# Performance work log

Measured on AMD Instinct MI355X. Metric: run time of the kernel, lower is better.

Reference implementation:

```python
import math
import jax, jax.numpy as jnp
from jax import lax

D_MODEL = 1024
BATCH = 2
SEQ = 8192
DEPTH = 4


N_EVEN = (DEPTH + 1) // 2
N_ODD = DEPTH // 2
N_MEM = 256
RMS_EPS = 1e-6

D_POOL = D_MODEL // 2
POOL_WINDOWS = (2, 4, 8, 16)
N_POOL_GROUPS = len(POOL_WINDOWS)
POOL_GROUP_DIM = D_POOL // N_POOL_GROUPS
D_CONV = D_MODEL // 2
CONV_WIDTH = 3
EVEN_IN = D_POOL + 3 * D_CONV
EVEN_MIX = D_POOL + D_CONV

D_S5 = D_MODEL // 2
S5_GROUP_DIM = 16
S5_GROUPS = D_S5 // S5_GROUP_DIM
S5_STATE = 64
S5_DT_MIN = 1e-3
S5_DT_MAX = 1e-1
D_HYENA = D_MODEL // 2
HYENA_ORDER = 2
HYENA_BANDS = 16
HYENA_EMB = 2 * HYENA_BANDS + 1
HYENA_FFN = 64
HYENA_TARGET = 1e-2
HYENA_SHORT_DECAY_PCT = 0.3
HYENA_LONG_DECAY_PCT = 1.5
ODD_IN = D_S5 + (HYENA_ORDER + 1) * D_HYENA
ODD_MIX = D_S5 + D_HYENA

XA_HEADS = 4
XA_HEAD_DIM = D_MODEL // XA_HEADS
D_FF = 4 * D_MODEL


def rms_norm(x, g):
    xf = x.astype(jnp.float32)
    y = xf * lax.rsqrt(jnp.mean(xf * xf, axis=-1, keepdims=True) + RMS_EPS)
    return (y * g.astype(jnp.float32)).astype(x.dtype)


def centred_conv3(u, w):
    up = jnp.pad(u, ((0, 0), (1, 1), (0, 0)))
    return w[0] * up[:, :-2] + w[1] * up[:, 1:-1] + w[2] * up[:, 2:]


def centred_window_mean(u, window):
    L = u.shape[1]
    h = window // 2
    uf = u.astype(jnp.float32)
    cs = jnp.cumsum(jnp.pad(uf, ((0, 0), (h + 1, h), (0, 0))), axis=1)
    s = cs[:, window:window + L] - cs[:, :L]
    t = jnp.arange(L)
    cnt = (jnp.minimum(t + h, L) - jnp.maximum(t - h, 0)).astype(jnp.float32)
    return (s / cnt[None, :, None]).astype(u.dtype)


def pool_mixer(u, w_group, scale):
    B, L, _ = u.shape
    ug = u.reshape(B, L, N_POOL_GROUPS, POOL_GROUP_DIM)
    pooled = jnp.stack([centred_window_mean(ug[:, :, g], win) for g, win in enumerate(POOL_WINDOWS)], axis=2) - ug
    y = jnp.einsum('blgc,gcd->blgd', pooled, w_group).reshape(B, L, D_POOL)
    return y * scale


def short_conv_mixer(b_gate, c_gate, h, conv_w):
    return b_gate * centred_conv3(c_gate * h, conv_w)


def _linear_recurrence(e1, e2):
    a1, b1 = e1
    a2, b2 = e2
    return a1 * a2, a2 * b1 + b2


def s5_mixer(u, lam_re, lam_im, log_dt, b_re, b_im, c_re, c_im, d_skip, w_glu):
    B, L, _ = u.shape
    f32 = jnp.float32
    uf = u.astype(f32)
    lam = lax.complex(jnp.minimum(lam_re.astype(f32), -1e-4), lam_im.astype(f32))
    dt = jnp.exp(log_dt.astype(f32))[..., None]
    lam_bar = jnp.exp(lam * dt)
    coef = (lam_bar - 1.0) / lam
    b_mat = lax.complex(b_re.astype(f32), b_im.astype(f32))
    c_mat = lax.complex(c_re.astype(f32), c_im.astype(f32))
    ug = uf.reshape(B, L, S5_GROUPS, S5_GROUP_DIM).astype(jnp.complex64)
    bu = jnp.einsum('blgh,gnh->blgn', ug, b_mat)
    ys = []
    for direction in range(2):
        a = jnp.broadcast_to(lam_bar[direction], bu.shape)
        _, states = lax.associative_scan(_linear_recurrence, (a, coef[direction] * bu), reverse=(direction == 1), axis=1)
        ys.append(jnp.einsum('blgn,ghn->blgh', states, c_mat[direction]).real)
    y = (ys[0] + ys[1]).reshape(B, L, D_S5) + d_skip.astype(f32) * uf
    g = jax.nn.gelu(y)
    out = g * jax.nn.sigmoid(g @ w_glu.astype(f32))
    return out.astype(u.dtype)


def hyena_filters(L, w1, b1, w2, b2, w3, freq):
    f32 = jnp.float32
    t_norm = jnp.linspace(0.0, 1.0, L, dtype=f32)[:, None]
    bands = jnp.linspace(1e-4, HYENA_BANDS - 1, HYENA_BANDS, dtype=f32)[None, :]
    ang = (2.0 * math.pi / L) * jnp.arange(L, dtype=f32)[:, None] * bands
    z = jnp.concatenate([t_norm, jnp.cos(ang), -jnp.sin(ang)], axis=-1)
    fr = freq.astype(f32)
    h = jnp.sin(fr * (z @ w1.astype(f32) + b1.astype(f32)))
    h = jnp.sin(fr * (h @ w2.astype(f32) + b2.astype(f32)))
    h = (h @ w3.astype(f32)).reshape(L, HYENA_ORDER, 2, D_HYENA)
    deltas = jnp.abs(jnp.linspace(math.log(HYENA_TARGET) / HYENA_LONG_DECAY_PCT, math.log(HYENA_TARGET) / HYENA_SHORT_DECAY_PCT, D_HYENA, dtype=f32))
    h = h * jnp.exp(-t_norm * deltas)[:, None, None, :]
    h = h / (jnp.sum(jnp.abs(h), axis=(0, 2), keepdims=True) + 1e-6)
    fwd = h[:, :, 0]
    bwd = h[:, :, 1]
    k = jnp.concatenate([fwd[:1] + bwd[:1], fwd[1:], jnp.zeros_like(fwd[:1]), bwd[:0:-1]], axis=0)
    return jnp.fft.rfft(k, n=2 * L, axis=0)


def fft_long_conv(u, k_f, bias):
    L = u.shape[1]
    uf = u.astype(jnp.float32)
    y = jnp.fft.irfft(jnp.fft.rfft(uf, n=2 * L, axis=1) * k_f[None], n=2 * L, axis=1)[:, :L]
    return (y + uf * bias.astype(jnp.float32)).astype(u.dtype)


def hyena_mixer(p, short_w, short_b, w1, b1, w2, b2, w3, freq, bias):
    L = p.shape[1]
    p = centred_conv3(p, short_w) + short_b
    g_out, g_mid, v = jnp.split(p, 3, axis=-1)
    k_f = hyena_filters(L, w1, b1, w2, b2, w3, freq)
    z = g_mid * fft_long_conv(v, k_f[:, 0], bias[0])
    return g_out * fft_long_conv(z, k_f[:, 1], bias[1])


def memory_cross_attention(xn, memn, wq, wk, wv, wo):
    B, L, _ = xn.shape
    q = (xn @ wq).reshape(B, L, XA_HEADS, XA_HEAD_DIM)
    k = (memn @ wk).reshape(B, -1, XA_HEADS, XA_HEAD_DIM)
    v = (memn @ wv).reshape(B, -1, XA_HEADS, XA_HEAD_DIM)
    s = jnp.einsum('blhd,bmhd->bhlm', q, k).astype(jnp.float32) * (XA_HEAD_DIM ** -0.5)
    pr = jax.nn.softmax(s, axis=-1).astype(v.dtype)
    o = jnp.einsum('bhlm,bmhd->blhd', pr, v).reshape(B, L, D_MODEL)
    return o @ wo


def squared_relu_mlp(xn, w1, w2):
    h = jax.nn.relu(xn @ w1)
    return (h * h) @ w2


def setup_inputs(seed: int = 0) -> dict:
    key = jax.random.key(seed)
    keys = iter(jax.random.split(key, 48))
    f32 = jnp.float32

    def normal(shape, scale):
        return scale * jax.random.normal(next(keys), shape, f32)

    def gain(shape):
        return 1.0 + normal(shape, 0.05)

    x = normal((BATCH, SEQ, D_MODEL), 1.0)
    mem = normal((BATCH, N_MEM, D_MODEL), 1.0)
    norm_mix = gain((DEPTH, 2, D_MODEL))
    norm_xattn = gain((DEPTH, 2, D_MODEL))
    norm_mem = gain((DEPTH, D_MODEL))
    norm_mlp = gain((DEPTH, 2, D_MODEL))
    xa_wq = normal((DEPTH, D_MODEL, D_MODEL), D_MODEL ** -0.5)
    xa_wk = normal((DEPTH, D_MODEL, D_MODEL), D_MODEL ** -0.5)
    xa_wv = normal((DEPTH, D_MODEL, D_MODEL), D_MODEL ** -0.5)
    xa_wo = normal((DEPTH, D_MODEL, D_MODEL), D_MODEL ** -0.5)
    mlp_w1 = normal((DEPTH, D_MODEL, D_FF), D_MODEL ** -0.5)
    mlp_w2 = normal((DEPTH, D_FF, D_MODEL), D_FF ** -0.5)
    ev_w_in = normal((N_EVEN, D_MODEL, EVEN_IN), D_MODEL ** -0.5)
    ev_pool_w = normal((N_EVEN, N_POOL_GROUPS, POOL_GROUP_DIM, POOL_GROUP_DIM), POOL_GROUP_DIM ** -0.5)
    ev_pool_scale = gain((N_EVEN, D_POOL))
    ev_conv_w = normal((N_EVEN, CONV_WIDTH, D_CONV), CONV_WIDTH ** -0.5)
    ev_w_out = normal((N_EVEN, EVEN_MIX, D_MODEL), EVEN_MIX ** -0.5)
    od_w_in = normal((N_ODD, D_MODEL, ODD_IN), D_MODEL ** -0.5)
    od_s5_lambda_re = -0.5 + normal((N_ODD, 2, S5_GROUPS, S5_STATE), 0.01)
    od_s5_lambda_im = math.pi * jnp.arange(S5_STATE, dtype=f32) + normal((N_ODD, 2, S5_GROUPS, S5_STATE), 0.01)
    od_s5_log_dt = jax.random.uniform(next(keys), (N_ODD, 2, S5_GROUPS), f32, math.log(S5_DT_MIN), math.log(S5_DT_MAX))
    od_s5_b_re = normal((N_ODD, S5_GROUPS, S5_STATE, S5_GROUP_DIM), (2 * S5_GROUP_DIM) ** -0.5)
    od_s5_b_im = normal((N_ODD, S5_GROUPS, S5_STATE, S5_GROUP_DIM), (2 * S5_GROUP_DIM) ** -0.5)
    od_s5_c_re = normal((N_ODD, 2, S5_GROUPS, S5_GROUP_DIM, S5_STATE), (2 * S5_STATE) ** -0.5)
    od_s5_c_im = normal((N_ODD, 2, S5_GROUPS, S5_GROUP_DIM, S5_STATE), (2 * S5_STATE) ** -0.5)
    od_s5_d = normal((N_ODD, D_S5), 1.0)
    od_s5_w_glu = normal((N_ODD, D_S5, D_S5), D_S5 ** -0.5)
    od_hy_short_w = normal((N_ODD, CONV_WIDTH, (HYENA_ORDER + 1) * D_HYENA), CONV_WIDTH ** -0.5)
    od_hy_short_b = normal((N_ODD, (HYENA_ORDER + 1) * D_HYENA), 0.02)
    od_hy_w1 = normal((N_ODD, HYENA_EMB, HYENA_FFN), HYENA_EMB ** -0.5)
    od_hy_b1 = normal((N_ODD, HYENA_FFN), 0.1)
    od_hy_w2 = normal((N_ODD, HYENA_FFN, HYENA_FFN), HYENA_FFN ** -0.5)
    od_hy_b2 = normal((N_ODD, HYENA_FFN), 0.1)
    od_hy_w3 = normal((N_ODD, HYENA_FFN, HYENA_ORDER * 2 * D_HYENA), HYENA_FFN ** -0.5)
    od_hy_freq = gain((N_ODD, HYENA_FFN))
    od_hy_bias = normal((N_ODD, HYENA_ORDER, D_HYENA), 1.0)
    od_w_out = normal((N_ODD, ODD_MIX, D_MODEL), ODD_MIX ** -0.5)
    return {
        'x': x, 'mem': mem,
        'norm_mix': norm_mix, 'norm_xattn': norm_xattn, 'norm_mem': norm_mem, 'norm_mlp': norm_mlp,
        'xa_wq': xa_wq, 'xa_wk': xa_wk, 'xa_wv': xa_wv, 'xa_wo': xa_wo,
        'mlp_w1': mlp_w1, 'mlp_w2': mlp_w2,
        'ev_w_in': ev_w_in, 'ev_pool_w': ev_pool_w, 'ev_pool_scale': ev_pool_scale,
        'ev_conv_w': ev_conv_w, 'ev_w_out': ev_w_out,
        'od_w_in': od_w_in, 'od_s5_lambda_re': od_s5_lambda_re, 'od_s5_lambda_im': od_s5_lambda_im,
        'od_s5_log_dt': od_s5_log_dt, 'od_s5_b_re': od_s5_b_re, 'od_s5_b_im': od_s5_b_im,
        'od_s5_c_re': od_s5_c_re, 'od_s5_c_im': od_s5_c_im, 'od_s5_d': od_s5_d, 'od_s5_w_glu': od_s5_w_glu,
        'od_hy_short_w': od_hy_short_w, 'od_hy_short_b': od_hy_short_b,
        'od_hy_w1': od_hy_w1, 'od_hy_b1': od_hy_b1, 'od_hy_w2': od_hy_w2, 'od_hy_b2': od_hy_b2,
        'od_hy_w3': od_hy_w3, 'od_hy_freq': od_hy_freq, 'od_hy_bias': od_hy_bias,
        'od_w_out': od_w_out,
    }


def reference(x, mem, norm_mix, norm_xattn, norm_mem, norm_mlp, xa_wq, xa_wk, xa_wv, xa_wo, mlp_w1, mlp_w2, ev_w_in, ev_pool_w, ev_pool_scale, ev_conv_w, ev_w_out, od_w_in, od_s5_lambda_re, od_s5_lambda_im, od_s5_log_dt, od_s5_b_re, od_s5_b_im, od_s5_c_re, od_s5_c_im, od_s5_d, od_s5_w_glu, od_hy_short_w, od_hy_short_b, od_hy_w1, od_hy_b1, od_hy_w2, od_hy_b2, od_hy_w3, od_hy_freq, od_hy_bias, od_w_out):
    for i in range(DEPTH):
        j = i // 2
        h = rms_norm(x, norm_mix[i, 0])
# ... rest of the reference not shown
```

## Files before the change

### kernel.hip

```cpp
#include <hip/hip_runtime.h>
#include <hip/hip_cooperative_groups.h>
#include <cstdio>
#include <cstdint>
namespace cg = cooperative_groups;

namespace pg8 {
#define PG8_LAS __attribute__((address_space(3)))
typedef unsigned short bf16_t;
typedef short bf16x8 __attribute__((ext_vector_type(8)));
typedef float f32x4 __attribute__((ext_vector_type(4)));
typedef unsigned u32x4 __attribute__((ext_vector_type(4)));
constexpr int BM = 256, BK = 64, HALF = 128, HTB = HALF * BK * 2  , STAGE_BYTES = 8 * HTB, NXCD = 8, WGM = 8;

__host__ __device__ __forceinline__ int lds_byte(int r, int c) { const int st = (r >> 4) * 2 + (c >> 5), rr = r & 15, cc = c & 31, ob = rr * 64 + cc * 2; return st * 1024 + (ob ^ (((ob >> 9) & 1) << 5)); }
__host__ __device__ __forceinline__ void stage_rc(int b, int& R, int& C) { const int st = b / 1024, sb = b % 1024, swz = sb ^ (((sb >> 9) & 1) << 5); R = (st >> 1) * 16 + swz / 64; C = (st & 1) * 32 + (swz % 64) / 2; }
__host__ __device__ __forceinline__ int perm32(int rho) { const int n = rho >> 4, i = rho & 15; return 8 * (i >> 2) + 4 * n + (i & 3); }

struct Unit { int pm, pn; const char* a; const char* b; };
struct Gemm { int K, lda, ldb; };

struct Sched {
    int nM, nN, nwg, G, c; const char* A; const char* Bt; size_t sa_m, sa_n, sb_n, sb_b;
    __device__ __forceinline__ bool next(int i, Unit& u) const {
        const long L = (long)i * G + c; if (L >= nwg) return false;
        int wgid = (int)L; { const int q = nwg / NXCD, r = nwg % NXCD, xcd = wgid % NXCD, off = wgid / NXCD; wgid = (xcd < r ? xcd * (q + 1) : r * (q + 1) + (xcd - r) * q) + off; }
        const int nig = WGM * nN, gid = wgid / nig, fm = gid * WGM, gsz = (nM - fm) < WGM ? (nM - fm) : WGM;
        u.pm = fm + ((wgid % nig) % gsz); u.pn = (wgid % nig) / gsz;
        u.a = A + (size_t)u.pm * sa_m + (size_t)u.pn * sa_n; u.b = Bt + (size_t)u.pn * sb_n + (size_t)(u.pm >> 5) * sb_b; return true;
    }
    __device__ __forceinline__ void a_ready(const Unit&) const {}
    __device__ __forceinline__ void done(const Unit&) const {}
};

__device__ __forceinline__ unsigned cvt_pk_bf16(float lo, float hi) { unsigned r; asm volatile("v_cvt_pk_bf16_f32 %0, %1, %2" : "=v"(r) : "v"(lo), "v"(hi)); return r; }
__device__ __forceinline__ float bfl(unsigned w) { return __uint_as_float(w << 16); }
__device__ __forceinline__ float bfh(unsigned w) { return __uint_as_float(w & 0xffff0000u); }

enum { EP_BF16 = 0, EP_RELU2 = 1, EP_F32S = 2, EP_ODDIN = 3, EP_VT = 4, EP_GLU = 5 };
struct EpiRT {
    static constexpr bool PERM = true, AFTER_DRAIN = false;
    int mode; void* O; void* O2; const void* aux; int ldc; float scale;
    __device__ __forceinline__ void operator()(const f32x4 (&acc)[2][2][4][2], const Unit& u, int wr, int wc, int fr, int fq) const {
#pragma unroll
        for (int ai = 0; ai < 2; ++ai)
#pragma unroll
            for (int m = 0; m < 4; ++m) {
                const int row = u.pm * BM + ai * HALF + wr * 64 + m * 16 + fr;
#pragma unroll
                for (int bj = 0; bj < 2; ++bj) {
                    const int col = u.pn * BM + bj * HALF + wc * 32 + 8 * fq;
                    f32x4 v0 = acc[ai][bj][m][0], v1 = acc[ai][bj][m][1];
                    if (mode == EP_BF16) {
                        u32x4 w; w.x = cvt_pk_bf16(v0[0], v0[1]); w.y = cvt_pk_bf16(v0[2], v0[3]); w.z = cvt_pk_bf16(v1[0], v1[1]); w.w = cvt_pk_bf16(v1[2], v1[3]);
                        *(u32x4*)((bf16_t*)O + (size_t)row * ldc + col) = w;
                    } else if (mode == EP_RELU2) {
#pragma unroll
                        for (int e = 0; e < 4; ++e) { float a = fmaxf(v0[e], 0.f), b = fmaxf(v1[e], 0.f); v0[e] = a * a; v1[e] = b * b; }
                        u32x4 w; w.x = cvt_pk_bf16(v0[0], v0[1]); w.y = cvt_pk_bf16(v0[2], v0[3]); w.z = cvt_pk_bf16(v1[0], v1[1]); w.w = cvt_pk_bf16(v1[2], v1[3]);
                        *(u32x4*)((bf16_t*)O + (size_t)row * ldc + col) = w;
                    } else if (mode == EP_F32S) {
                        float* o = (float*)O + (size_t)row * ldc + col;
                        *(f32x4*)o = v0 * scale; *(f32x4*)(o + 4) = v1 * scale;
                    } else if (mode == EP_ODDIN) {
                        if (col < 512) {
                            u32x4 w; w.x = cvt_pk_bf16(v0[0], v0[1]); w.y = cvt_pk_bf16(v0[2], v0[3]); w.z = cvt_pk_bf16(v1[0], v1[1]); w.w = cvt_pk_bf16(v1[2], v1[3]);
                            *(u32x4*)((bf16_t*)O + (size_t)row * 512 + col) = w;
                        } else {
                            bf16_t* pt = (bf16_t*)O2 + (size_t)(col - 512) * 16384 + row;
#pragma unroll
                            for (int e = 0; e < 4; ++e) { pt[(size_t)e * 16384] = (bf16_t)(cvt_pk_bf16(v0[e], 0.f) & 0xffffu); pt[(size_t)(e + 4) * 16384] = (bf16_t)(cvt_pk_bf16(v1[e], 0.f) & 0xffffu); }
                        }
                    } else if (mode == EP_VT) {
                        bf16_t* vt = (bf16_t*)O + ((size_t)(row >> 8) * 1024 + col) * 256 + (row & 255);
#pragma unroll
                        for (int e = 0; e < 4; ++e) { vt[(size_t)e * 256] = (bf16_t)(cvt_pk_bf16(v0[e], 0.f) & 0xffffu); vt[(size_t)(e + 4) * 256] = (bf16_t)(cvt_pk_bf16(v1[e], 0.f) & 0xffffu); }
                    } else {
                        const u32x4 gw = *(const u32x4*)((const bf16_t*)aux + (size_t)row * 512 + col);
                        float g[8] = {bfl(gw.x), bfh(gw.x), bfl(gw.y), bfh(gw.y), bfl(gw.z), bfh(gw.z), bfl(gw.w), bfh(gw.w)};
                        float o[8];
#pragma unroll
                        for (int e = 0; e < 4; ++e) { o[e] = g[e] / (1.f + __expf(-v0[e])); o[e + 4] = g[e + 4] / (1.f + __expf(-v1[e])); }
                        u32x4 w; w.x = cvt_pk_bf16(o[0], o[1]); w.y = cvt_pk_bf16(o[2], o[3]); w.z = cvt_pk_bf16(o[4], o[5]); w.w = cvt_pk_bf16(o[6], o[7]);
                        *(u32x4*)((bf16_t*)O + (size_t)row * ldc + col) = w;
                    }
                }
            }
    }
};
template <class Epi, class Sched, bool ALIGN_EPI = false, bool SP2 = false>
__device__ __forceinline__ void gemm_phase(PG8_LAS unsigned char* lds, const Gemm g, const Sched& S, const Epi& E, const int tid) {
    const int wid = __builtin_amdgcn_readfirstlane(tid >> 6), lane = tid & 63, wr = wid >> 2, wc = wid & 3, fr = lane & 15, fq = lane >> 4;
    const int K = g.K, nt = K / BK;
    unsigned voffA[2], voffB[2];
#pragma unroll
    for (int i = 0; i < 2; ++i) { int R, C; stage_rc(tid * 16 + i * 8192, R, C); const int Rb = Epi::PERM ? ((R & ~31) + perm32(R & 31)) : R;
// ... 79 lines not shown
            }
        }
        if constexpr (ALIGN_EPI) { if (wr == 0) PG8_BAR; }
        if constexpr (!Epi::AFTER_DRAIN) { E(acc, cur, wr, wc, fr, fq); S.done(cur); }
        if (!has_next) break;
#pragma unroll
        for (int a = 0; a < 2; ++a)
#pragma unroll
            for (int b = 0; b < 2; ++b)
#pragma unroll
                for (int m = 0; m < 4; ++m)
#pragma unroll
                    for (int n = 0; n < 2; ++n) acc[a][b][m][n] = (f32x4){0.f, 0.f, 0.f, 0.f};
        cur = nxt; cA = nA; cB = nB; ++ui;
        if constexpr (ALIGN_EPI) { if (wr == 1) PG8_BAR; }
    }
    PG8_WAIT_V(0);
    if constexpr (!ALIGN_EPI) { if (wr == 0) PG8_BAR; }
    PG8_BAR;
    if constexpr (Epi::AFTER_DRAIN) { E.fused(acc, cur, wr, wc, fr, fq, lds, wid, lane); S.done(cur); }
#undef PG8_SA
#undef PG8_SB
#undef PG8_STAGE
#undef PG8_LDA
#undef PG8_LDB
#undef PG8_MMA
#undef PG8_WAIT_V
#undef PG8_WAIT_L
#undef PG8_BAR
#undef PG8_SCHED
}
}

typedef unsigned short bf16;
typedef float f32x4 __attribute__((ext_vector_type(4)));
typedef unsigned u32x4 __attribute__((ext_vector_type(4)));
typedef unsigned u32x2 __attribute__((ext_vector_type(2)));
constexpr int L_SEQ = 8192, T_TOK = 16384, D = 1024, FF = 4096, NMEMT = 512;
constexpr int NFFT = 16384;
constexpr float RMS_EPS = 1e-6f;
constexpr int LDS_BYTES = 155648;
constexpr size_t MiB = 1u << 20;
constexpr size_t WS_NORMS = 0;
constexpr size_t WS_KT0B = 8192;
constexpr size_t WS_BAR = 16384, WS_BAR_BYTES = 16384;
constexpr size_t WS_TW = 65536;
constexpr size_t WS_S5F = 1 * MiB;
constexpr size_t WS_H2 = 4 * MiB;
constexpr size_t WS_MN = 6 * MiB;
constexpr size_t WS_KB = 7 * MiB;
constexpr size_t WS_VT = 8 * MiB;
constexpr size_t WS_PART = 9 * MiB;
constexpr size_t WS_W = 16 * MiB;
constexpr size_t W_IN = 0, W_OUT = 4 * MiB, W_Q = 6 * MiB, W_K = 8 * MiB, W_V = 10 * MiB, W_O = 12 * MiB, W_1 = 14 * MiB, W_2 = 22 * MiB, W_GLU = 30 * MiB;
constexpr size_t WS_HN = 48 * MiB;
constexpr size_t WS_MIXOUT = 80 * MiB;
constexpr size_t WS_MIXIN = 112 * MiB;
constexpr size_t WS_R = 144 * MiB;
constexpr size_t R_P = 0;
constexpr size_t R_Q = 0, R_SC = 32 * MiB, R_PROB = 96 * MiB;
constexpr size_t R_H = 0;
constexpr size_t R_SPEC = 0, R_KT = 64 * MiB, R_PT = 64 * MiB, R_Y = 64 * MiB, R_PS5 = 112 * MiB, R_G = 128 * MiB, R_YT = 144 * MiB;
constexpr size_t WS_END = WS_R + 160 * MiB;

struct Args { const float* in[37]; float* out; unsigned char* ws; };
constexpr int TAB_OFF = LDS_BYTES - 512;
__device__ __forceinline__ const void* ldptr(const unsigned char* lds, int i) {
    const volatile unsigned* p = (const volatile unsigned*)(lds + TAB_OFF) + 2 * i;
    const unsigned lo = __builtin_amdgcn_readfirstlane(p[0]), hi = __builtin_amdgcn_readfirstlane(p[1]);
    return (const void*)(((unsigned long long)hi << 32) | lo);
}

__device__ __forceinline__ float bf2f(bf16 v) { return __uint_as_float((unsigned)v << 16); }
__device__ __forceinline__ unsigned f2bf(float f) { unsigned u = __float_as_uint(f); return (u + 0x7fffu + ((u >> 16) & 1u)) >> 16; }
__device__ __forceinline__ unsigned pk2(float lo, float hi) { return f2bf(lo) | (f2bf(hi) << 16); }
__device__ __forceinline__ float wave_sum(float v) {
#pragma unroll
    for (int o = 1; o < 64; o <<= 1) v += __shfl_xor(v, o);
    return v;
}
__device__ __forceinline__ float wave_max(float v) {
#pragma unroll
    for (int o = 1; o < 64; o <<= 1) v = fmaxf(v, __shfl_xor(v, o));
    return v;
}
#define XB_TMO      128
#define XB_XCNT(j)  (256  + 64 * (j))
#define XB_XSUB(j)  (1280 + 64 * (j))
#define XB_XGEN(j)  (2304 + 64 * (j))
#define XB_TOP      3328
#define XB_TOPGEN   3392
#define XCD_BAR_WORDS 3456
#define XB_SPIN_CAP (1u << 18)

__device__ __forceinline__ unsigned xb_ld(unsigned* p)              { return __hip_atomic_load(p, __ATOMIC_RELAXED, __HIP_MEMORY_SCOPE_AGENT); }
__device__ __forceinline__ unsigned xb_add(unsigned* p, unsigned v) { return __hip_atomic_fetch_add(p, v, __ATOMIC_RELAXED, __HIP_MEMORY_SCOPE_AGENT); }
__device__ __forceinline__ unsigned xb_xcc_id() { return (unsigned)__builtin_amdgcn_s_getreg((3 << 11) | 20) & 0xFu; }
#define XB_SPIN(cond, bar) do { unsigned _sp = 0; while (cond) { __builtin_amdgcn_s_sleep(1); \
    if ((++_sp & 255u) == 0u) { if (xb_ld(&(bar)[XB_TMO])) break; if (_sp > XB_SPIN_CAP) { atomicAdd(&(bar)[XB_TMO], 1u); break; } } } } while (0)

struct XcdBarrier {
    unsigned* bar; unsigned x;
    volatile __attribute__((address_space(3))) unsigned* st;
};

__device__ __forceinline__ XcdBarrier xcd_barrier_post(unsigned* bar, volatile __attribute__((address_space(3))) unsigned* st) {
    XcdBarrier b; b.bar = bar; b.x = xb_xcc_id(); b.st = st;
// ... 249 lines not shown
                LDS_FENCE();
            }
            if (!PASSB) S5F[((((size_t)d * 2 + b) * 32 + gq) * 32 + chunk) * 64 + n] = make_float2(sr, si);
        }
    }
}

enum { OP_CONVERT = 0, OP_F2, OP_F3, OP_GEMM_K, OP_GEMM_V, OP_GEMM_IN, OP_MIX1, OP_MIX2, OP_GEMM_GLU, OP_GEMM_OUT, OP_NORM_MIX, OP_GEMM_Q, OP_GEMM_S, OP_SOFTMAX, OP_GEMM_PV,
       OP_GEMM_O, OP_NORM_XA, OP_GEMM_UP, OP_GEMM_DOWN, OP_NORM_MLP, OP_COUNT };

__global__ void __launch_bounds__(512, 2) fwd_kernel(Args args) {
    extern __shared__ __attribute__((aligned(16))) unsigned char lds[];
    cg::grid_group grid = cg::this_grid();
#define GRID_SYNC() do { xcd_barrier(xbar); } while (0)
    { const int tid = threadIdx.x;
    if (tid < 37) ((unsigned long long*)(lds + TAB_OFF))[tid] = (unsigned long long)args.in[tid];
    if (tid == 37) ((unsigned long long*)(lds + TAB_OFF))[37] = (unsigned long long)args.out;
    if (tid == 38) ((unsigned long long*)(lds + TAB_OFF))[38] = (unsigned long long)args.ws;
      if (tid == 40 || tid == 41) ((unsigned*)(lds + TAB_OFF + 384))[tid - 40] = 0u; }
    __syncthreads();
    XcdBarrier xbar = xcd_barrier_post((unsigned*)(args.ws + WS_BAR), (volatile __attribute__((address_space(3))) unsigned*)(lds + TAB_OFF + 384));
    asm volatile("s_waitcnt vmcnt(0) lgkmcnt(0)" ::: "memory"); __syncthreads(); grid.sync();
#define INP(i) ((const float*)ldptr(lds, (i)))
    for (int layer_ = 0; layer_ < 4; ++layer_) {
#ifndef REPEAT_MASK
#define REPEAT_MASK 0u
#endif
        for (int opi = 0; opi < OP_COUNT * 2; ++opi) {
            const int op = opi >> 1;
            if ((opi & 1) && !((REPEAT_MASK >> op) & 1u)) continue;
            int tid = threadIdx.x; asm volatile("" : "+v"(tid));
            int bid = blockIdx.x; asm volatile("" : "+s"(bid));
            int G = gridDim.x; asm volatile("" : "+s"(G));
            int layer = layer_; asm volatile("" : "+s"(layer));
            const int lane = tid & 63, wave = __builtin_amdgcn_readfirstlane(tid >> 6);
            const int gw = bid * 8 + wave, NGW = G * 8, gt = bid * 512 + tid, GT = G * 512;
            const int jj = layer >> 1; const bool odd = (layer & 1) != 0;
            unsigned char* ws = (unsigned char*)ldptr(lds, 38);
            float* X = (float*)ldptr(lds, 37);
            float* KT0B = (float*)(ws + WS_KT0B); float2* TW = (float2*)(ws + WS_TW);
            float2* S5F = (float2*)(ws + WS_S5F); float* H2 = (float*)(ws + WS_H2);
            bf16* MN = (bf16*)(ws + WS_MN); bf16* KB = (bf16*)(ws + WS_KB); bf16* VT = (bf16*)(ws + WS_VT);
            unsigned char* WB = ws + WS_W;
            bf16* HN = (bf16*)(ws + WS_HN); bf16* MIXOUT = (bf16*)(ws + WS_MIXOUT); bf16* MIXIN = (bf16*)(ws + WS_MIXIN);
            unsigned char* R = ws + WS_R;

            bool do_sync = true;
            pg8::Gemm g{0, 0, 0}; pg8::Sched S{}; pg8::EpiRT E{}; bool is_gemm = false;
            S.G = G; S.c = bid; S.sa_n = 0; S.sb_b = 0;
            auto setg = [&](const void* A, int lda, const void* Bt, int ldb, int M, int N, int K) {
                g.K = K; g.lda = lda; g.ldb = ldb; S.nM = M / 256; S.nN = N / 256; S.nwg = S.nM * S.nN; S.A = (const char*)A; S.Bt = (const char*)Bt;
                S.sa_m = (size_t)256 * lda * 2; S.sb_n = (size_t)256 * ldb * 2; is_gemm = true; };
            switch (op) {
            case OP_GEMM_K: setg(MN, D, WB + W_K, D, NMEMT, D, D); E.mode = pg8::EP_BF16; E.O = KB; E.ldc = D; do_sync = false; break;
            case OP_GEMM_V: setg(MN, D, WB + W_V, D, NMEMT, D, D); E.mode = pg8::EP_VT; E.O = VT; do_sync = false; break;
            case OP_GEMM_IN: setg(HN, D, WB + W_IN, D, T_TOK, 2048, D);
                if (!odd) { E.mode = pg8::EP_BF16; E.O = R + R_P; E.ldc = 2048; } else { E.mode = pg8::EP_ODDIN; E.O = R + R_PS5; E.O2 = R + R_PT; } break;
            case OP_GEMM_GLU: if (odd) { setg(R + R_G, 512, WB + W_GLU, 512, T_TOK, 512, 512); E.mode = pg8::EP_GLU; E.O = MIXIN; E.ldc = D; E.aux = R + R_G; } break;
            case OP_GEMM_OUT: setg(MIXIN, D, WB + W_OUT, D, T_TOK, D, D); E.mode = pg8::EP_BF16; E.O = MIXOUT; E.ldc = D; break;
            case OP_GEMM_Q: setg(HN, D, WB + W_Q, D, T_TOK, D, D); E.mode = pg8::EP_BF16; E.O = R + R_Q; E.ldc = D; break;
            case OP_GEMM_S: setg(R + R_Q, D, KB, D, T_TOK, D, 256); S.sa_n = 512; S.sb_n = 512; S.sb_b = (size_t)256 * D * 2;
                E.mode = pg8::EP_F32S; E.O = R + R_SC; E.ldc = D; E.scale = 0.0625f; break;
            case OP_GEMM_PV: setg(R + R_PROB, D, VT, 256, T_TOK, D, 256); S.sa_n = 512; S.sb_n = (size_t)256 * 256 * 2; S.sb_b = (size_t)1024 * 256 * 2;
                E.mode = pg8::EP_BF16; E.O = R + R_Q; E.ldc = D; break;
            case OP_GEMM_O: setg(R + R_Q, D, WB + W_O, D, T_TOK, D, D); E.mode = pg8::EP_BF16; E.O = MIXOUT; E.ldc = D; break;
            case OP_GEMM_UP: setg(HN, D, WB + W_1, D, T_TOK, FF, D); E.mode = pg8::EP_RELU2; E.O = R + R_H; E.ldc = FF; break;
            case OP_GEMM_DOWN: setg(R + R_H, FF, WB + W_2, FF, T_TOK, D, FF); E.mode = pg8::EP_BF16; E.O = MIXOUT; E.ldc = D; break;
            default: break;
            }
            if (is_gemm) {
                pg8::gemm_phase<pg8::EpiRT, pg8::Sched, true, true>((PG8_LAS unsigned char*)lds, g, S, E, tid);
                __syncthreads();
                if (do_sync) GRID_SYNC();
                continue;
            }
            if (op == OP_CONVERT) {
                float* scr = (float*)(lds + wave * 16384);
                const float* Win = odd ? INP(17) + (size_t)jj * D * 2048 : INP(12) + (size_t)jj * D * 2048;
                const float* Wout = odd ? INP(36) + (size_t)jj * D * D : INP(16) + (size_t)jj * D * D;
                const int inc0 = odd ? 0 : 512;
                const int I_IN = (D / 64) * ((2048 - inc0) / 32), I_SQ = (D / 64) * (D / 32), I_1 = (D / 64) * (FF / 32), I_2 = (FF / 64) * (D / 32), I_GLU = odd ? (512 / 64) * (512 / 32) : 0;
                const int NIT = I_IN + 5 * I_SQ + I_1 + I_2 + I_GLU;
                for (int it = gw; it < NIT; it += NGW) {
                    int r = it;
                    if (r < I_IN) { transpose_item(Win + inc0, 2048, 2048 - inc0, (bf16*)(WB + W_IN) + (size_t)inc0 * D, D, scr, r, lane); continue; } r -= I_IN;
                    if (r < I_SQ) { transpose_item(Wout, D, D, (bf16*)(WB + W_OUT), D, scr, r, lane); continue; } r -= I_SQ;
                    if (r < I_SQ) { transpose_item(INP(6) + (size_t)layer * D * D, D, D, (bf16*)(WB + W_Q), D, scr, r, lane); continue; } r -= I_SQ;
                    if (r < I_SQ) { transpose_item(INP(7) + (size_t)layer * D * D, D, D, (bf16*)(WB + W_K), D, scr, r, lane); continue; } r -= I_SQ;
                    if (r < I_SQ) { transpose_item(INP(8) + (size_t)layer * D * D, D, D, (bf16*)(WB + W_V), D, scr, r, lane); continue; } r -= I_SQ;
                    if (r < I_SQ) { transpose_item(INP(9) + (size_t)layer * D * D, D, D, (bf16*)(WB + W_O), D, scr, r, lane); continue; } r -= I_SQ;
                    if (r < I_1) { transpose_item(INP(10) + (size_t)layer * D * FF, FF, FF, (bf16*)(WB + W_1), D, scr, r, lane); continue; } r -= I_1;
                    if (r < I_2) { transpose_item(INP(11) + (size_t)layer * FF * D, D, D, (bf16*)(WB + W_2), FF, scr, r, lane); continue; } r -= I_2;
                    transpose_item(INP(26) + (size_t)jj * 512 * 512, 512, 512, (bf16*)(WB + W_GLU), 512, scr, r, lane);
                }
                if (!odd) {
                    const float* Wg = INP(13) + (size_t)jj * 4 * 128 * 128; const float* psc = INP(14) + (size_t)jj * 512;
                    for (int o = gt; o < D * 512; o += GT) { const int k = o >> 9, n = o & 511, gq = n >> 7, d = n & 127;
                        const float* wr_ = Win + (size_t)k * 2048 + gq * 128; const float* wg = Wg + (size_t)gq * 128 * 128 + d; float acc = 0.f;
#pragma unroll 8
                        for (int c = 0; c < 128; ++c) acc += wr_[c] * wg[c * 128];
                        ((bf16*)(WB + W_IN))[(size_t)n * D + k] = (bf16)f2bf(acc * psc[n]); }
                }
                for (int m = gw; m < NMEMT; m += NGW) norm_row(INP(1) + (size_t)m * D, nullptr, nullptr, nullptr, INP(4) + (size_t)layer * D, MN + (size_t)m * D, lane);
                if (layer == 0) {
                    for (int m = gw; m < T_TOK; m += NGW) norm_row(INP(0) + (size_t)m * D, X + (size_t)m * D, nullptr, nullptr, INP(2), HN + (size_t)m * D, lane);
                    for (int k = gt; k < 8192; k += GT) { float sn, cs; sincospif((float)k * (2.0f / 16384.0f), &sn, &cs); TW[k] = make_float2(cs, -sn); }
                }
                if (odd) {
                    __syncthreads();
                    float* zs = (float*)lds; float* h1s = zs + 8 * 36;
                    const float* w1 = INP(29) + (size_t)jj * 33 * 64; const float* b1 = INP(30) + jj * 64; const float* w2 = INP(31) + (size_t)jj * 64 * 64; const float* b2 = INP(32) + jj * 64; const float* fr = INP(34) + jj * 64;
                    for (int tb = bid; tb < L_SEQ / 8; tb += G) {
                        __syncthreads();
                        if (tid < 8 * 33) { const int tl = tid / 33, k = tid % 33, t = tb * 8 + tl; float z;
                            if (k == 0) z = (float)t / (float)(L_SEQ - 1);
                            else { const int bnd = (k - 1) & 15; const float band = 1e-4f + (float)bnd * ((15.0f - 1e-4f) / 15.0f); const float ang = ((float)(2.0 * 3.14159265358979323846 / L_SEQ) * (float)t) * band;
                                z = (k <= 16) ? cosf(ang) : -sinf(ang); }
                            zs[tl * 36 + k] = z; }
                        __syncthreads();
                        const int tl = tid >> 6, j = tid & 63;
                        { float a = b1[j];
                            for (int k = 0; k < 33; ++k) a += zs[tl * 36 + k] * w1[k * 64 + j];
                            h1s[tl * 64 + j] = sinf(fr[j] * a); }
                        __syncthreads();
                        { float a = b2[j];
                            for (int k = 0; k < 64; ++k) a += h1s[tl * 64 + k] * w2[k * 64 + j];
                            H2[(size_t)(tb * 8 + tl) * 64 + j] = sinf(fr[j] * a); }
                    }
                }
            } else if (op == OP_F2) {
                if (!odd) continue;
                float* hs = (float*)lds; float* KT = (float*)(R + R_KT); float* PART = (float*)(ws + WS_PART);
                const float* w3 = INP(33) + (size_t)jj * 64 * 2048;
                for (int it = bid; it < 512; it += G) {
                    const int tt = it >> 2, cq = it & 3;
                    __syncthreads();
                    for (int e = tid; e < 64 * 64; e += 512) hs[(e >> 6) * 65 + (e & 63)] = H2[(size_t)tt * 4096 + e];
                    __syncthreads();
                    const int t = tt * 64 + lane; const float tn = (float)t / (float)(L_SEQ - 1);
                    for (int i = 0; i < 16; ++i) {
                        const int col = cq * 512 + wave * 64 + 4 * i;
                        float a0 = 0.f, a1 = 0.f, a2 = 0.f, a3 = 0.f;
#pragma unroll 8
                        for (int k = 0; k < 64; ++k) { const float h = hs[lane * 65 + k]; const f32x4 w = *(const f32x4*)(w3 + (size_t)k * 2048 + col); a0 += h * w.x; a1 += h * w.y; a2 += h * w.z; a3 += h * w.w; }
                        const int o = col >> 10, dir = (col >> 9) & 1, c0 = col & 511;
                        float av[4] = {a0, a1, a2, a3};
#pragma unroll
                        for (int e = 0; e < 4; ++e) { const int c = c0 + e;
                            const float lo_ = -4.605170185988091f / 1.5f, hi_ = -4.605170185988091f / 0.3f;
                            const float delta = fabsf(lo_ + (float)c * ((hi_ - lo_) / 511.0f));
                            const float v = av[e] * expf(-tn * delta);
                            const float sa = wave_sum(fabsf(v));
                            if (lane == 0) PART[(size_t)tt * 2048 + col + e] = sa;
                            float* kr = KT + (size_t)(o * 512 + c) * NFFT;
                            if (dir == 0) kr[t] = v; else if (t > 0) kr[NFFT - t] = v; else KT0B[o * 512 + c] = v; }
                    }
                }
            } else if (op == OP_F3) {
                if (!odd) continue;
                float2* x = (float2*)lds; const float* KT = (const float*)(R + R_KT); unsigned* SPEC = (unsigned*)(R + R_SPEC);
                float2* twl = (float2*)(lds + TWL_OFF);
                for (int k = tid; k < 1024; k += 512) twl[k] = TW[k];
                for (int f = bid; f < 1024; f += G) {
                    __syncthreads();
                    const float* kr = KT + (size_t)f * NFFT;
                    for (int p = tid; p < NFFT; p += 512) { float v = (p == L_SEQ) ? 0.f : kr[p]; if (p == 0) v += KT0B[f]; x[PADI(p)] = make_float2(v, 0.f); }
                    __syncthreads();
                    fft_fwd(x, twl, tid);
                    float nsum; { const float* PART = (const float*)(ws + WS_PART) + (size_t)(f >> 9) * 1024 + (f & 511);
                        nsum = (PART[(size_t)lane * 2048] + PART[(size_t)lane * 2048 + 512]) + (PART[(size_t)(lane + 64) * 2048] + PART[(size_t)(lane + 64) * 2048 + 512]); nsum = wave_sum(nsum); }
                    const float inv = 1.0f / ((nsum + 1e-6f) * (float)NFFT);
                    for (int p = tid; p < NFFT; p += 512) { const float2 a = x[PADI(p)]; SPEC[(size_t)f * NFFT + p] = pk2(a.x * inv, a.y * inv); }
                }
            } else if (op == OP_MIX1) {
                if (!odd) {
                    const bf16* P = (const bf16*)(R + R_P); const float* cw = INP(15) + (size_t)jj * 3 * 512;
                    for (int item = gt; item < T_TOK * 128; item += GT) {
                        const int row = item >> 7, c8 = item & 127, t = row & (L_SEQ - 1);
                        float o[8];
                        if (c8 < 64) {
                            const int c = c8 * 8, h = 1 << (c >> 7); const int lo = max(t - h, 0), hi = min(t + h, L_SEQ);
                            float s[8] = {0.f, 0.f, 0.f, 0.f, 0.f, 0.f, 0.f, 0.f};
                            const bf16* base = P + (size_t)(row - t) * 2048 + c;
                            for (int tau = lo; tau < hi; ++tau) { const u32x4 w = *(const u32x4*)(base + (size_t)tau * 2048);
                                s[0] += pg8::bfl(w.x); s[1] += pg8::bfh(w.x); s[2] += pg8::bfl(w.y); s[3] += pg8::bfh(w.y); s[4] += pg8::bfl(w.z); s[5] += pg8::bfh(w.z); s[6] += pg8::bfl(w.w); s[7] += pg8::bfh(w.w); }
                            const u32x4 w = *(const u32x4*)(base + (size_t)t * 2048); const float ic = 1.0f / (float)(hi - lo);
                            o[0] = s[0] * ic - pg8::bfl(w.x); o[1] = s[1] * ic - pg8::bfh(w.x); o[2] = s[2] * ic - pg8::bfl(w.y); o[3] = s[3] * ic - pg8::bfh(w.y);
                            o[4] = s[4] * ic - pg8::bfl(w.z); o[5] = s[5] * ic - pg8::bfh(w.z); o[6] = s[6] * ic - pg8::bfl(w.w); o[7] = s[7] * ic - pg8::bfh(w.w);
                        } else {
                            const int c = (c8 - 64) * 8; const bf16* pr = P + (size_t)row * 2048 + c;
                            float acc[8] = {0.f, 0.f, 0.f, 0.f, 0.f, 0.f, 0.f, 0.f};
#pragma unroll
                            for (int dt = -1; dt <= 1; ++dt) {
                                if (t + dt < 0 || t + dt >= L_SEQ) continue;
                                const u32x4 cg_ = *(const u32x4*)(pr + (ptrdiff_t)dt * 2048 + 1024), hv = *(const u32x4*)(pr + (ptrdiff_t)dt * 2048 + 1536);
                                const f32x4 wa = *(const f32x4*)(cw + (dt + 1) * 512 + c), wb = *(const f32x4*)(cw + (dt + 1) * 512 + c + 4);
                                acc[0] += wa.x * pg8::bfl(cg_.x) * pg8::bfl(hv.x); acc[1] += wa.y * pg8::bfh(cg_.x) * pg8::bfh(hv.x); acc[2] += wa.z * pg8::bfl(cg_.y) * pg8::bfl(hv.y); acc[3] += wa.w * pg8::bfh(cg_.y) * pg8::bfh(hv.y);
                                acc[4] += wb.x * pg8::bfl(cg_.z) * pg8::bfl(hv.z); acc[5] += wb.y * pg8::bfh(cg_.z) * pg8::bfh(hv.z); acc[6] += wb.z * pg8::bfl(cg_.w) * pg8::bfl(hv.w); acc[7] += wb.w * pg8::bfh(cg_.w) * pg8::bfh(hv.w);
                            }
                            const u32x4 bg = *(const u32x4*)(pr + 512);
                            o[0] = acc[0] * pg8::bfl(bg.x); o[1] = acc[1] * pg8::bfh(bg.x); o[2] = acc[2] * pg8::bfl(bg.y); o[3] = acc[3] * pg8::bfh(bg.y);
                            o[4] = acc[4] * pg8::bfl(bg.z); o[5] = acc[5] * pg8::bfh(bg.z); o[6] = acc[6] * pg8::bfl(bg.w); o[7] = acc[7] * pg8::bfh(bg.w);
                        }
                        u32x4 w; w.x = pk2(o[0], o[1]); w.y = pk2(o[2], o[3]); w.z = pk2(o[4], o[5]); w.w = pk2(o[6], o[7]);
                        *(u32x4*)(MIXIN + (size_t)row * D + c8 * 8) = w;
                    }
                } else {
                    s5_pass<false>(lds, tid, bid, G, (const bf16*)(R + R_PS5), S5F, nullptr, nullptr, INP(18) + (size_t)jj * 2 * 32 * 64, INP(19) + (size_t)jj * 2 * 32 * 64, INP(20) + (size_t)jj * 2 * 32,
                                   INP(21) + (size_t)jj * 32 * 64 * 16, INP(22) + (size_t)jj * 32 * 64 * 16, nullptr, nullptr, nullptr);
                    __syncthreads();
                    float2* x = (float2*)lds; const bf16* PT = (const bf16*)(R + R_PT); const unsigned* SPEC = (const unsigned*)(R + R_SPEC); bf16* YT = (bf16*)(R + R_YT);
                    const float* sw = INP(27) + (size_t)jj * 3 * 1536; const float* sbv = INP(28) + (size_t)jj * 1536; const float* hb = INP(35) + (size_t)jj * 2 * 512;
                    float2* twl = (float2*)(lds + TWL_OFF);
                    for (int k = tid; k < 1024; k += 512) twl[k] = TW[k];
                    for (int c = bid; c < 512; c += G) {
                        int tid_h = threadIdx.x; asm volatile("" : "+v"(tid_h));
                        const bf16* r_go = PT + (size_t)c * T_TOK; const bf16* r_gm = PT + (size_t)(512 + c) * T_TOK; const bf16* r_v = PT + (size_t)(1024 + c) * T_TOK;
                        const float go0 = sw[c], go1 = sw[1536 + c], go2 = sw[3072 + c], gob = sbv[c];
                        const float gm0 = sw[512 + c], gm1 = sw[1536 + 512 + c], gm2 = sw[3072 + 512 + c], gmb = sbv[512 + c];
                        const float v0 = sw[1024 + c], v1 = sw[1536 + 1024 + c], v2 = sw[3072 + 1024 + c], vb = sbv[1024 + c];
                        const float bias0 = hb[c], bias1 = hb[512 + c];
                        __syncthreads();
                        for (int t = tid_h; t < L_SEQ; t += 512) { x[PADI(t)] = make_float2(hy_sc(r_v, t, v0, v1, v2, vb), hy_sc(r_v + L_SEQ, t, v0, v1, v2, vb)); x[PADI(L_SEQ) + PADI(t)] = make_float2(0.f, 0.f); }
// ... 73 lines not shown
```

Before: 5.073 ms.

## Run Hyena filter projection F2 on the bf16 MFMA GEMM path with a fused epilogue

Replaces the scalar fp32 F2 stage (H2 × w3 projection plus decay, scatter into the FFT kernel buffer and abs-sum partials) with the shared bf16 GEMM scheduler. H2 is now stored as bf16 padded to K=128 with zeros, and w3 is transposed into a new weight slot padded the same way. A new epilogue mode applies the exponential decay, writes the FFT kernel layout and computes per-128-row abs partial sums with shuffles. F3 now reads 64 row-partials per filter instead of 128. This trades the scalar FMA loop and per-element wave reductions for matrix-core throughput, at the cost of bf16 precision in the filter values.

Result: faster. 4.542 ms (-10.5%).

```diff
diff --git a/kernel.hip b/kernel.hip
--- a/kernel.hip
+++ b/kernel.hip
@@ -36,11 +36,37 @@
 __device__ __forceinline__ float bfl(unsigned w) { return __uint_as_float(w << 16); }
 __device__ __forceinline__ float bfh(unsigned w) { return __uint_as_float(w & 0xffff0000u); }
 
-enum { EP_BF16 = 0, EP_RELU2 = 1, EP_F32S = 2, EP_ODDIN = 3, EP_VT = 4, EP_GLU = 5 };
+enum { EP_BF16 = 0, EP_RELU2 = 1, EP_F32S = 2, EP_ODDIN = 3, EP_VT = 4, EP_GLU = 5, EP_F2 = 6 };
 struct EpiRT {
     static constexpr bool PERM = true, AFTER_DRAIN = false;
     int mode; void* O; void* O2; const void* aux; int ldc; float scale;
     __device__ __forceinline__ void operator()(const f32x4 (&acc)[2][2][4][2], const Unit& u, int wr, int wc, int fr, int fq) const {
+        if (mode == EP_F2) {
+            float* KT = (float*)O; float* KT0B = (float*)O2; float* PART = (float*)const_cast<void*>(aux);
+#pragma unroll
+            for (int bj = 0; bj < 2; ++bj) {
+                const int col0 = u.pn * BM + bj * HALF + wc * 32 + 8 * fq, o = col0 >> 10, dir = (col0 >> 9) & 1, c0 = col0 & 511;
+                float cs[8], dl[8];
+#pragma unroll
+                for (int e = 0; e < 8; ++e) { cs[e] = 0.f; const float lo_ = -4.605170185988091f / 1.5f, hi_ = -4.605170185988091f / 0.3f; dl[e] = fabsf(lo_ + (float)(c0 + e) * ((hi_ - lo_) / 511.0f)); }
+#pragma unroll
+                for (int ai = 0; ai < 2; ++ai)
+#pragma unroll
+                    for (int m = 0; m < 4; ++m) {
+                        const int t = u.pm * BM + ai * HALF + wr * 64 + m * 16 + fr; const float tn = (float)t / 8191.0f;
+#pragma unroll
+                        for (int e = 0; e < 8; ++e) {
+                            const float v = acc[ai][bj][m][e >> 2][e & 3] * __expf(-tn * dl[e]); cs[e] += fabsf(v);
+                            float* kr = KT + (size_t)(o * 512 + c0 + e) * 16384;
+                            if (dir == 0) kr[t] = v; else if (t > 0) kr[16384 - t] = v; else KT0B[o * 512 + c0 + e] = v;
+                        }
+                    }
+#pragma unroll
+                for (int e = 0; e < 8; ++e) { float s = cs[e]; s += __shfl_xor(s, 1); s += __shfl_xor(s, 2); s += __shfl_xor(s, 4); s += __shfl_xor(s, 8);
+                    if (fr == 0) PART[(size_t)(u.pm * 2 + wr) * 2048 + col0 + e] = s; }
+            }
+            return;
+        }
 #pragma unroll
         for (int ai = 0; ai < 2; ++ai)
 #pragma unroll
@@ -226,7 +252,7 @@
 constexpr size_t WS_VT = 8 * MiB;
 constexpr size_t WS_PART = 9 * MiB;
 constexpr size_t WS_W = 16 * MiB;
-constexpr size_t W_IN = 0, W_OUT = 4 * MiB, W_Q = 6 * MiB, W_K = 8 * MiB, W_V = 10 * MiB, W_O = 12 * MiB, W_1 = 14 * MiB, W_2 = 22 * MiB, W_GLU = 30 * MiB;
+constexpr size_t W_IN = 0, W_OUT = 4 * MiB, W_Q = 6 * MiB, W_K = 8 * MiB, W_V = 10 * MiB, W_O = 12 * MiB, W_1 = 14 * MiB, W_2 = 22 * MiB, W_GLU = 30 * MiB, W_3T = 31 * MiB;
 constexpr size_t WS_HN = 48 * MiB;
 constexpr size_t WS_MIXOUT = 80 * MiB;
 constexpr size_t WS_MIXIN = 112 * MiB;
@@ -582,6 +608,7 @@
                 g.K = K; g.lda = lda; g.ldb = ldb; S.nM = M / 256; S.nN = N / 256; S.nwg = S.nM * S.nN; S.A = (const char*)A; S.Bt = (const char*)Bt;
                 S.sa_m = (size_t)256 * lda * 2; S.sb_n = (size_t)256 * ldb * 2; is_gemm = true; };
             switch (op) {
+            case OP_F2: if (odd) { setg(H2, 128, WB + W_3T, 128, L_SEQ, 2048, 128); E.mode = pg8::EP_F2; E.O = R + R_KT; E.O2 = KT0B; E.aux = ws + WS_PART; } break;
             case OP_GEMM_K: setg(MN, D, WB + W_K, D, NMEMT, D, D); E.mode = pg8::EP_BF16; E.O = KB; E.ldc = D; do_sync = false; break;
             case OP_GEMM_V: setg(MN, D, WB + W_V, D, NMEMT, D, D); E.mode = pg8::EP_VT; E.O = VT; do_sync = false; break;
             case OP_GEMM_IN: setg(HN, D, WB + W_IN, D, T_TOK, 2048, D);
@@ -609,8 +636,8 @@
                 const float* Win = odd ? INP(17) + (size_t)jj * D * 2048 : INP(12) + (size_t)jj * D * 2048;
                 const float* Wout = odd ? INP(36) + (size_t)jj * D * D : INP(16) + (size_t)jj * D * D;
                 const int inc0 = odd ? 0 : 512;
-                const int I_IN = (D / 64) * ((2048 - inc0) / 32), I_SQ = (D / 64) * (D / 32), I_1 = (D / 64) * (FF / 32), I_2 = (FF / 64) * (D / 32), I_GLU = odd ? (512 / 64) * (512 / 32) : 0;
-                const int NIT = I_IN + 5 * I_SQ + I_1 + I_2 + I_GLU;
+                const int I_IN = (D / 64) * ((2048 - inc0) / 32), I_SQ = (D / 64) * (D / 32), I_1 = (D / 64) * (FF / 32), I_2 = (FF / 64) * (D / 32), I_GLU = odd ? (512 / 64) * (512 / 32) : 0, I_W3 = odd ? 64 : 0;
+                const int NIT = I_IN + 5 * I_SQ + I_1 + I_2 + I_GLU + I_W3;
                 for (int it = gw; it < NIT; it += NGW) {
                     int r = it;
                     if (r < I_IN) { transpose_item(Win + inc0, 2048, 2048 - inc0, (bf16*)(WB + W_IN) + (size_t)inc0 * D, D, scr, r, lane); continue; } r -= I_IN;
@@ -621,8 +648,10 @@
                     if (r < I_SQ) { transpose_item(INP(9) + (size_t)layer * D * D, D, D, (bf16*)(WB + W_O), D, scr, r, lane); continue; } r -= I_SQ;
                     if (r < I_1) { transpose_item(INP(10) + (size_t)layer * D * FF, FF, FF, (bf16*)(WB + W_1), D, scr, r, lane); continue; } r -= I_1;
                     if (r < I_2) { transpose_item(INP(11) + (size_t)layer * FF * D, D, D, (bf16*)(WB + W_2), FF, scr, r, lane); continue; } r -= I_2;
-                    transpose_item(INP(26) + (size_t)jj * 512 * 512, 512, 512, (bf16*)(WB + W_GLU), 512, scr, r, lane);
+                    if (r < I_GLU) { transpose_item(INP(26) + (size_t)jj * 512 * 512, 512, 512, (bf16*)(WB + W_GLU), 512, scr, r, lane); continue; } r -= I_GLU;
+                    transpose_item(INP(33) + (size_t)jj * 64 * 2048, 2048, 2048, (bf16*)(WB + W_3T), 128, scr, r, lane);
                 }
+                if (odd) { bf16* w3t = (bf16*)(WB + W_3T); for (int e = gt; e < 2048 * 64; e += GT) w3t[(size_t)(e >> 6) * 128 + 64 + (e & 63)] = 0; }
                 if (!odd) {
                     const float* Wg = INP(13) + (size_t)jj * 4 * 128 * 128; const float* psc = INP(14) + (size_t)jj * 512;
                     for (int o = gt; o < D * 512; o += GT) { const int k = o >> 9, n = o & 511, gq = n >> 7, d = n & 127;
@@ -655,35 +684,7 @@
                         __syncthreads();
                         { float a = b2[j];
                             for (int k = 0; k < 64; ++k) a += h1s[tl * 64 + k] * w2[k * 64 + j];
-                            H2[(size_t)(tb * 8 + tl) * 64 + j] = sinf(fr[j] * a); }
-                    }
-                }
-            } else if (op == OP_F2) {
-                if (!odd) continue;
-                float* hs = (float*)lds; float* KT = (float*)(R + R_KT); float* PART = (float*)(ws + WS_PART);
-                const float* w3 = INP(33) + (size_t)jj * 64 * 2048;
-                for (int it = bid; it < 512; it += G) {
-                    const int tt = it >> 2, cq = it & 3;
-                    __syncthreads();
-                    for (int e = tid; e < 64 * 64; e += 512) hs[(e >> 6) * 65 + (e & 63)] = H2[(size_t)tt * 4096 + e];
-                    __syncthreads();
-                    const int t = tt * 64 + lane; const float tn = (float)t / (float)(L_SEQ - 1);
-                    for (int i = 0; i < 16; ++i) {
-                        const int col = cq * 512 + wave * 64 + 4 * i;
-                        float a0 = 0.f, a1 = 0.f, a2 = 0.f, a3 = 0.f;
-#pragma unroll 8
-                        for (int k = 0; k < 64; ++k) { const float h = hs[lane * 65 + k]; const f32x4 w = *(const f32x4*)(w3 + (size_t)k * 2048 + col); a0 += h * w.x; a1 += h * w.y; a2 += h * w.z; a3 += h * w.w; }
-                        const int o = col >> 10, dir = (col >> 9) & 1, c0 = col & 511;
-                        float av[4] = {a0, a1, a2, a3};
-#pragma unroll
-                        for (int e = 0; e < 4; ++e) { const int c = c0 + e;
-                            const float lo_ = -4.605170185988091f / 1.5f, hi_ = -4.605170185988091f / 0.3f;
-                            const float delta = fabsf(lo_ + (float)c * ((hi_ - lo_) / 511.0f));
-                            const float v = av[e] * expf(-tn * delta);
-                            const float sa = wave_sum(fabsf(v));
-                            if (lane == 0) PART[(size_t)tt * 2048 + col + e] = sa;
-                            float* kr = KT + (size_t)(o * 512 + c) * NFFT;
-                            if (dir == 0) kr[t] = v; else if (t > 0) kr[NFFT - t] = v; else KT0B[o * 512 + c] = v; }
+                            bf16* H2b = (bf16*)H2; H2b[(size_t)(tb * 8 + tl) * 128 + j] = (bf16)f2bf(sinf(fr[j] * a)); H2b[(size_t)(tb * 8 + tl) * 128 + 64 + j] = 0; }
                     }
                 }
             } else if (op == OP_F3) {
@@ -698,7 +699,7 @@
                     __syncthreads();
                     fft_fwd(x, twl, tid);
                     float nsum; { const float* PART = (const float*)(ws + WS_PART) + (size_t)(f >> 9) * 1024 + (f & 511);
-                        nsum = (PART[(size_t)lane * 2048] + PART[(size_t)lane * 2048 + 512]) + (PART[(size_t)(lane + 64) * 2048] + PART[(size_t)(lane + 64) * 2048 + 512]); nsum = wave_sum(nsum); }
+                        nsum = wave_sum(PART[(size_t)lane * 2048] + PART[(size_t)lane * 2048 + 512]); }
                     const float inv = 1.0f / ((nsum + 1e-6f) * (float)NFFT);
                     for (int p = tid; p < NFFT; p += 512) { const float2 a = x[PADI(p)]; SPEC[(size_t)f * NFFT + p] = pk2(a.x * inv, a.y * inv); }
                 }
```
